# Kernel tuning notes

Measured on AMD Instinct MI355X. Metric: run time of the kernel, lower is better.

The kernel has to match this reference:

```python
import math
import jax, jax.numpy as jnp
from jax import lax
import numpy as np

D_MODEL = 2048
BATCH = 8
SEQ = 2048
DEPTH = 2

HEAD_DIM = 64
GROUP_WIDTH = D_MODEL // 4
D_MIX = 4 * GROUP_WIDTH
H_A = GROUP_WIDTH // HEAD_DIM
G_A = 2
CMP_BLK = 32
CMP_STRIDE = 16
CMP_HIDDEN = 128
SLC_BLK = 64
N_SEL = 8
WIN_A = 512
H_B = GROUP_WIDTH // HEAD_DIM
G_B = 2
WIN_B = 128
CONV_CH = GROUP_WIDTH
CONV_W = 3
H_D = GROUP_WIDTH // HEAD_DIM
DILATED = ((128, 1), (512, 4), (2048, 16))
NUM_BUCKETS = 32
MAX_DISTANCE = 2048
N_BIAS_HEADS = H_A + H_B + H_D
BLOCK = 128
RMS_EPS = 1e-6
NEG = -1e30
FORCE = 1e4

SEG_SIZES = (
    H_A * HEAD_DIM,
    G_A * HEAD_DIM, G_A * HEAD_DIM,
    G_A * HEAD_DIM, G_A * HEAD_DIM,
    G_A * HEAD_DIM, G_A * HEAD_DIM,
    3 * H_A,
    GROUP_WIDTH,
    H_B * HEAD_DIM, G_B * HEAD_DIM, G_B * HEAD_DIM, GROUP_WIDTH,
    CONV_CH, CONV_CH, CONV_CH, GROUP_WIDTH,
    H_D * HEAD_DIM, H_D * HEAD_DIM, H_D * HEAD_DIM, GROUP_WIDTH,
)
D_IN = sum(SEG_SIZES)


def rms_norm(x, w):
    xf = x.astype(jnp.float32)
    y = xf * lax.rsqrt(jnp.mean(xf * xf, axis=-1, keepdims=True) + RMS_EPS)
    return (y * w.astype(jnp.float32)).astype(x.dtype)


def t5_bucket(dist):
    exact = NUM_BUCKETS // 2
    d = jnp.maximum(dist, 0)
    large = exact + (jnp.log(jnp.maximum(d, exact).astype(jnp.float32) / exact)
                     / math.log(MAX_DISTANCE / exact) * (NUM_BUCKETS - exact)).astype(jnp.int32)
    return jnp.where(d < exact, d, jnp.minimum(large, NUM_BUCKETS - 1))


def masked_softmax(s, mask):
    s = jnp.where(mask, s, NEG)
    e = jnp.where(mask, jnp.exp(s - jnp.max(s, axis=-1, keepdims=True)), 0.0)
    return e / jnp.maximum(jnp.sum(e, axis=-1, keepdims=True), 1e-30)


def to_heads(t, n):
    b, s, _ = t.shape
    return t.reshape(b, s, n, HEAD_DIM).transpose(0, 2, 1, 3)


def from_heads(t):
    b, n, s, hd = t.shape
    return t.transpose(0, 2, 1, 3).reshape(b, s, n * hd)


def banded_attention(q, k, v, max_dist, bias_tab, dist_scale=1, sink=None):
    b, h, s, hd = q.shape
    hkv = k.shape[1]
    r = h // hkv
    nprev = -(-max_dist // BLOCK)
    nb = -(-s // BLOCK)
    sp = nb * BLOCK
    pad = sp - s
    qp = jnp.pad(q, ((0, 0), (0, 0), (0, pad), (0, 0)))
    kp = jnp.pad(k, ((0, 0), (0, 0), (nprev * BLOCK, pad), (0, 0))).reshape(b, hkv, nb + nprev, BLOCK, hd)
    vp = jnp.pad(v, ((0, 0), (0, 0), (nprev * BLOCK, pad), (0, 0))).reshape(b, hkv, nb + nprev, BLOCK, hd)
    kw = jnp.concatenate([kp[:, :, j:j + nb] for j in range(nprev + 1)], axis=3)
    vw = jnp.concatenate([vp[:, :, j:j + nb] for j in range(nprev + 1)], axis=3)
    wlen = (nprev + 1) * BLOCK
    qb = qp.reshape(b, hkv, r, nb, BLOCK, hd)
    sc = jnp.einsum('bgrcqd,bgckd->bgrcqk', qb, kw).astype(jnp.float32) * (hd ** -0.5)
    qi = jnp.arange(BLOCK)[:, None]
    kj = jnp.arange(wlen)[None, :]
    dist = qi - kj + nprev * BLOCK
    kpos = jnp.arange(nb)[:, None, None] * BLOCK + kj[None] - nprev * BLOCK
    mask = (dist >= 0)[None] & (dist <= max_dist)[None] & (kpos >= 0)
    bias = bias_tab[t5_bucket(dist * dist_scale)].astype(jnp.float32)
    bias = bias.transpose(2, 0, 1).reshape(hkv, r, BLOCK, wlen)[None, :, :, None]
    sc = jnp.where(mask, sc + bias, NEG)
    lse = jax.nn.logsumexp(sc, axis=-1)
    if sink is not None:
        lse = jnp.logaddexp(lse, sink.astype(jnp.float32).reshape(hkv, r)[None, :, :, None, None])
    p = jnp.exp(sc - lse[..., None])
    o = jnp.einsum('bgrcqk,bgckd->bgrcqd', p, vw).reshape(b, h, sp, hd)[:, :, :s]
    return o, lse.reshape(b, h, sp)[:, :, :s]


def nsa_mixer(q, kc, vc, ks, vs, kw, vw, gates, cmp_pos, cmp_w1, cmp_w2, bias_tab):
    b, h, s, hd = q.shape
    g = kc.shape[1]
    r = h // g
    scale = hd ** -0.5
    t_pos = jnp.arange(s)
    qg = q.reshape(b, g, r, s, hd)

    n_cmp = (s - CMP_BLK) // CMP_STRIDE + 1
    cmp_start = jnp.arange(n_cmp) * CMP_STRIDE
    tok = cmp_start[:, None] + jnp.arange(CMP_BLK)[None]

    def compress(t, pos, w1, w2):
        blocks = t[:, :, tok] + pos
        flat = blocks.reshape(b, g, n_cmp, CMP_BLK * hd)
        return jax.nn.silu(flat @ w1) @ w2

    kcmp = compress(kc, cmp_pos[0], cmp_w1[0], cmp_w2[0])
    vcmp = compress(vc, cmp_pos[1], cmp_w1[1], cmp_w2[1])
    dist_c = t_pos[:, None] - (cmp_start + CMP_BLK - 1)[None]
    bias_c = bias_tab[t5_bucket(dist_c)].astype(jnp.float32).transpose(2, 0, 1).reshape(g, r, s, n_cmp)
    sc = jnp.einsum('bgrsd,bgcd->bgrsc', qg, kcmp).astype(jnp.float32) * scale + bias_c
    p_cmp = masked_softmax(sc, dist_c >= 0)
    o_cmp = jnp.einsum('bgrsc,bgcd->bgrsd', p_cmp, vcmp).reshape(b, h, s, hd)

    n_slc = s // SLC_BLK
    n_sel = min(N_SEL, n_slc)
    slc_start = jnp.arange(n_slc) * SLC_BLK
    overlap = ((cmp_start[:, None] < slc_start[None] + SLC_BLK)
               & (cmp_start[:, None] + CMP_BLK > slc_start[None])).astype(jnp.float32)
    imp = jnp.einsum('bgrsc,cn->bgsn', p_cmp, overlap)
    cur = (t_pos // SLC_BLK)[:, None]
    blk = jnp.arange(n_slc)[None]
    forced = (blk == 0) | (blk == cur) | (blk == cur - 1)
    imp = jnp.where(blk > cur, NEG, jnp.where(forced, FORCE, imp))
    _, sel = lax.top_k(imp, n_sel)
    ksb = ks.reshape(b, g, n_slc, SLC_BLK, hd)
    vsb = vs.reshape(b, g, n_slc, SLC_BLK, hd)
    tab_g = bias_tab.reshape(NUM_BUCKETS, g, r).transpose(1, 0, 2)
    gather = jax.vmap(jax.vmap(lambda blocks, ids: blocks[ids]))
    n_tok = n_sel * SLC_BLK

    def sel_chunk(args):
        qc, idc, tq = args
        nq = tq.shape[0]
        kg = gather(ksb, idc).reshape(b, g, nq, n_tok, hd)
        vg = gather(vsb, idc).reshape(b, g, nq, n_tok, hd)
        kpos = (idc[..., None] * SLC_BLK + jnp.arange(SLC_BLK)).reshape(b, g, nq, n_tok)
        dist = tq[:, None] - kpos
        bias = jax.vmap(lambda tb, bk: tb[bk], in_axes=(0, 1), out_axes=1)(tab_g, t5_bucket(dist))
        bias = jnp.moveaxis(bias, -1, 2).astype(jnp.float32)
        sc_s = jnp.einsum('bgrqd,bgqtd->bgrqt', qc, kg).astype(jnp.float32) * scale + bias
        p = masked_softmax(sc_s, (dist >= 0)[:, :, None])
        return jnp.einsum('bgrqt,bgqtd->bgrqd', p, vg)

    nchunk = s // BLOCK
    q_ch = jnp.moveaxis(qg.reshape(b, g, r, nchunk, BLOCK, hd), 3, 0)
    id_ch = jnp.moveaxis(sel.reshape(b, g, nchunk, BLOCK, n_sel), 2, 0)
    t_ch = t_pos.reshape(nchunk, BLOCK)
    o_slc = lax.map(sel_chunk, (q_ch, id_ch, t_ch))
    o_slc = jnp.moveaxis(o_slc, 0, 3).reshape(b, h, s, hd)

    o_win, _ = banded_attention(q, kw, vw, WIN_A - 1, bias_tab)

    gt = jax.nn.sigmoid(gates.astype(jnp.float32)).reshape(b, s, 3, h).transpose(2, 0, 3, 1)[..., None]
    return gt[0] * o_cmp + gt[1] * o_slc + gt[2] * o_win


def short_conv_mixer(bg, cg, hx, conv_w):
    u = cg * hx
    y = lax.conv_general_dilated(u, conv_w[:, None, :].astype(u.dtype), window_strides=(1,),
                                 padding=[(CONV_W - 1, 0)], dimension_numbers=('NWC', 'WIO', 'NWC'),
                                 feature_group_count=u.shape[-1])
    return bg * y


def dilated_mixer(q, k, v, bias_tab):
    b, h, s, hd = q.shape
    outs, lses = [], []
    for window, dil in DILATED:
        def split(t):
            return t.reshape(b, h, s // dil, dil, hd).transpose(0, 3, 1, 2, 4).reshape(b * dil, h, s // dil, hd)
        o, lse = banded_attention(split(q), split(k), split(v), window // dil, bias_tab, dist_scale=dil)
        outs.append(o.reshape(b, dil, h, s // dil, hd).transpose(0, 2, 3, 1, 4).reshape(b, h, s, hd))
        lses.append(lse.reshape(b, dil, h, s // dil).transpose(0, 2, 3, 1).reshape(b, h, s))
    wts = jax.nn.softmax(jnp.stack(lses), axis=0)
    return jnp.einsum('pbhs,pbhsd->bhsd', wts, jnp.stack(outs))


def hybrid_layer(x, norm_w, w_in, w_out, conv_w, sinks, cmp_pos, cmp_w1, cmp_w2, rel_bias):
    hn = rms_norm(x, norm_w)
    proj = hn @ w_in
    offs = np.cumsum(SEG_SIZES)[:-1].tolist()
    (aq, akc, avc, aks, avs, akw, avw, agates, agate,
     bq, bk, bv, bgate, cb, cc, ch, cgate, dq, dk, dv, dgate) = jnp.split(proj, offs, axis=-1)

    o_a = nsa_mixer(to_heads(aq, H_A), to_heads(akc, G_A), to_heads(avc, G_A), to_heads(aks, G_A),
                    to_heads(avs, G_A), to_heads(akw, G_A), to_heads(avw, G_A), agates,
                    cmp_pos, cmp_w1, cmp_w2, rel_bias[:, :H_A])
    o_b, _ = banded_attention(to_heads(bq, H_B), to_heads(bk, G_B), to_heads(bv, G_B), WIN_B - 1,
                              rel_bias[:, H_A:H_A + H_B], sink=sinks)
    o_c = short_conv_mixer(cb, cc, ch, conv_w)
    o_d = dilated_mixer(to_heads(dq, H_D), to_heads(dk, H_D), to_heads(dv, H_D), rel_bias[:, H_A + H_B:])

    mix = jnp.concatenate([
        from_heads(o_a).astype(x.dtype) * jax.nn.silu(agate),
        from_heads(o_b).astype(x.dtype) * jax.nn.silu(bgate),
        o_c.astype(x.dtype) * jax.nn.silu(cgate),
        from_heads(o_d).astype(x.dtype) * jax.nn.silu(dgate),
    ], axis=-1)
    return x + (mix @ w_out).astype(x.dtype)


def setup_inputs(seed: int = 0) -> dict:
    key = jax.random.key(seed)
    ks = jax.random.split(key, 12)
    f32 = jnp.float32
    x = jax.random.normal(ks[0], (BATCH, SEQ, D_MODEL), f32)
    norm_w = 1.0 + 0.02 * jax.random.normal(ks[1], (DEPTH, D_MODEL), f32)
    w_in = jax.random.normal(ks[2], (DEPTH, D_MODEL, D_IN), f32) * D_MODEL ** -0.5
    w_out = jax.random.normal(ks[3], (DEPTH, D_MIX, D_MODEL), f32) * D_MIX ** -0.5
    conv_w = jax.random.normal(ks[4], (DEPTH, CONV_W, CONV_CH), f32) * CONV_W ** -0.5
    sinks = 0.5 * jax.random.normal(ks[5], (DEPTH, H_B), f32)
    cmp_pos = 0.1 * jax.random.normal(ks[6], (DEPTH, 2, CMP_BLK, HEAD_DIM), f32)
    cmp_w1 = jax.random.normal(ks[7], (DEPTH, 2, CMP_BLK * HEAD_DIM, CMP_HIDDEN), f32) * (CMP_BLK * HEAD_DIM) ** -0.5
    cmp_w2 = jax.random.normal(ks[8], (DEPTH, 2, CMP_HIDDEN, HEAD_DIM), f32) * CMP_HIDDEN ** -0.5
    rel_bias = 0.5 * jax.random.normal(ks[9], (NUM_BUCKETS, N_BIAS_HEADS), f32)
    final_norm_w = 1.0 + 0.02 * jax.random.normal(ks[10], (D_MODEL,), f32)
    return {"x": x, "norm_w": norm_w, "w_in": w_in, "w_out": w_out, "conv_w": conv_w,
            "sinks": sinks, "cmp_pos": cmp_pos, "cmp_w1": cmp_w1, "cmp_w2": cmp_w2,
            "rel_bias": rel_bias, "final_norm_w": final_norm_w}


def reference(x, norm_w, w_in, w_out, conv_w, sinks, cmp_pos, cmp_w1, cmp_w2, rel_bias, final_norm_w):
    for layer in range(DEPTH):
        x = hybrid_layer(x, norm_w[layer], w_in[layer], w_out[layer], conv_w[layer], sinks[layer],
                         cmp_pos[layer], cmp_w1[layer], cmp_w2[layer], rel_bias)
    return rms_norm(x, final_norm_w)
```

## Files before the change

kernel.hip:

```cpp
#include <hip/hip_runtime.h>
#include <hip/hip_cooperative_groups.h>
#include <cstdio>
#include <cstdint>
namespace cg = cooperative_groups;

namespace pg8 {
#define PG8_LAS __attribute__((address_space(3)))
typedef unsigned short bf16_t;
typedef short bf16x8 __attribute__((ext_vector_type(8)));
typedef float f32x4 __attribute__((ext_vector_type(4)));
typedef unsigned u32x4 __attribute__((ext_vector_type(4)));
constexpr int BM = 256, BK = 64, HALF = 128, HTB = HALF * BK * 2  , STAGE_BYTES = 8 * HTB, NXCD = 8, WGM = 8;

__host__ __device__ __forceinline__ int lds_byte(int r, int c) { const int st = (r >> 4) * 2 + (c >> 5), rr = r & 15, cc = c & 31, ob = rr * 64 + cc * 2; return st * 1024 + (ob ^ (((ob >> 9) & 1) << 5)); }
__host__ __device__ __forceinline__ void stage_rc(int b, int& R, int& C) { const int st = b / 1024, sb = b % 1024, swz = sb ^ (((sb >> 9) & 1) << 5); R = (st >> 1) * 16 + swz / 64; C = (st & 1) * 32 + (swz % 64) / 2; }
__host__ __device__ __forceinline__ int perm32(int rho) { const int n = rho >> 4, i = rho & 15; return 8 * (i >> 2) + 4 * n + (i & 3); }

struct Unit { int pm, pn; };
struct Gemm { const bf16_t* A; const bf16_t* Bt; int M, N, K; };

struct StaticOrder {
    int nM, nN, nwg, G, c;
    __host__ __device__ void init(int M, int N, int G_, int c_) { nM = M / BM; nN = N / BM; nwg = nM * nN; G = G_; c = c_; }
    __host__ __device__ bool next(int i, Unit& u) const {
        const long L = (long)i * G + c; if (L >= nwg) return false;
        int wgid = (int)L; { const int q = nwg / NXCD, r = nwg % NXCD, xcd = wgid % NXCD, off = wgid / NXCD; wgid = (xcd < r ? xcd * (q + 1) : r * (q + 1) + (xcd - r) * q) + off; }
        const int nig = WGM * nN, gid = wgid / nig, fm = gid * WGM, gsz = (nM - fm) < WGM ? (nM - fm) : WGM;
        u.pm = fm + ((wgid % nig) % gsz); u.pn = (wgid % nig) / gsz; return true;
    }
    __device__ __forceinline__ void a_ready(const Unit&) const {}
    __device__ __forceinline__ void done(const Unit&) const {}
};


__device__ __forceinline__ unsigned cvt_pk_bf16(float lo, float hi) { unsigned r; asm volatile("v_cvt_pk_bf16_f32 %0, %1, %2" : "=v"(r) : "v"(lo), "v"(hi)); return r; }
struct EpiBf16 {
    static constexpr bool PERM = true, AFTER_DRAIN = false;
    bf16_t* O; int ldc;
    __device__ __forceinline__ void operator()(const f32x4 (&acc)[2][2][4][2], const Unit& u, int wr, int wc, int fr, int fq) const {
        const int row0 = u.pm * BM + wr * 64 + fr; const int col0 = u.pn * BM + wc * 32 + 8 * fq;
#pragma unroll
        for (int ai = 0; ai < 2; ++ai)
#pragma unroll
            for (int m = 0; m < 4; ++m) { bf16_t* rowp = O + (size_t)(row0 + ai * HALF + m * 16) * ldc + col0;
#pragma unroll
                for (int bj = 0; bj < 2; ++bj) { const f32x4 v0 = acc[ai][bj][m][0], v1 = acc[ai][bj][m][1];
                    u32x4 w; w.x = cvt_pk_bf16(v0[0], v0[1]); w.y = cvt_pk_bf16(v0[2], v0[3]); w.z = cvt_pk_bf16(v1[0], v1[1]); w.w = cvt_pk_bf16(v1[2], v1[3]);
                    *(u32x4*)(rowp + bj * HALF) = w; } }
    }
};
struct EpiResid {
    static constexpr bool PERM = false, AFTER_DRAIN = false;
    const float* base; float* out; int ldc;
    __device__ __forceinline__ void operator()(const f32x4 (&acc)[2][2][4][2], const Unit& u, int wr, int wc, int fr, int fq) const {
        const int col0 = u.pn * BM + wc * 32 + 4 * fq;
#pragma unroll
        for (int ai = 0; ai < 2; ++ai)
#pragma unroll
            for (int m = 0; m < 4; ++m) { const size_t off = (size_t)(u.pm * BM + ai * HALF + wr * 64 + m * 16 + fr) * ldc + col0;
#pragma unroll
                for (int bj = 0; bj < 2; ++bj)
#pragma unroll
                    for (int n = 0; n < 2; ++n) { const f32x4 bs = *(const f32x4*)(base + off + bj * HALF + n * 16); *(f32x4*)(out + off + bj * HALF + n * 16) = bs + acc[ai][bj][m][n]; } }
    }
};

template <class Epi, class Sched, bool ALIGN_EPI = false, bool SP2 = false>
__device__ __forceinline__ void gemm_phase(PG8_LAS unsigned char* lds, const Gemm g, const Sched& S, const Epi& E) {
    int tid_ = threadIdx.x; asm volatile("" : "+v"(tid_));
    const int tid = tid_, wid = __builtin_amdgcn_readfirstlane(tid >> 6), lane = tid & 63, wr = wid >> 2, wc = wid & 3, fr = lane & 15, fq = lane >> 4;
    const int K = g.K, nt = K / BK;
    unsigned voffA[2], voffB[2];
#pragma unroll
    for (int i = 0; i < 2; ++i) { int R, C; stage_rc(tid * 16 + i * 8192, R, C); const int Rb = Epi::PERM ? ((R & ~31) + perm32(R & 31)) : R;
        voffA[i] = (unsigned)(R * K + C) * 2u; voffB[i] = (unsigned)(Rb * K + C) * 2u; }
    const size_t kstep = (size_t)(BK * 2);
    const size_t hstep = (size_t)HALF * K * 2;
    const size_t tstep = 2 * hstep;
    const unsigned ldsw = (unsigned)wid * 1024u;
    const unsigned ldsm0 = __builtin_amdgcn_readfirstlane((unsigned)(unsigned long long)lds + ldsw);
    const int aoff = lds_byte(wr * 64 + fr, fq * 8), boff = lds_byte(wc * 32 + fr, fq * 8);
#define PG8_SA(b, h) (((b) * 2 + (h)) * HTB)
#define PG8_SB(b, h) ((4 + (b) * 2 + (h)) * HTB)
#define PG8_STAGE(bufoff, gbase, voff) do { _Pragma("unroll") for (int _i = 0; _i < 2; ++_i) \
        asm volatile("s_mov_b32 m0, %0\n\ts_nop 0\n\tglobal_load_lds_dwordx4 %1, %2" :: "s"(ldsm0 + (unsigned)((bufoff) + _i * 8192)), "v"((voff)[_i]), "s"((const char*)(gbase)) : "m0", "memory"); } while (0)
#define PG8_LDA(dst, b, h) do { _Pragma("unroll") for (int m = 0; m < 4; ++m) _Pragma("unroll") for (int k = 0; k < 2; ++k) dst[m][k] = *(const PG8_LAS bf16x8*)(lds + PG8_SA(b, h) + aoff + m * 2048 + k * 1024); } while (0)
#define PG8_LDB(dst, b, h) do { _Pragma("unroll") for (int n = 0; n < 2; ++n) _Pragma("unroll") for (int k = 0; k < 2; ++k) dst[n][k] = *(const PG8_LAS bf16x8*)(lds + PG8_SB(b, h) + boff + n * 2048 + k * 1024); } while (0)
#define PG8_MMA(ai, bj, At, Bt) do { __builtin_amdgcn_s_setprio(1); _Pragma("unroll") for (int m = 0; m < 4; ++m) _Pragma("unroll") for (int n = 0; n < 2; ++n) _Pragma("unroll") for (int k = 0; k < 2; ++k) \
        acc[ai][bj][m][n] = __builtin_amdgcn_mfma_f32_16x16x32_bf16(Bt[n][k], At[m][k], acc[ai][bj][m][n], 0, 0, 0); __builtin_amdgcn_s_setprio(0); } while (0)
#define PG8_WAIT_V(n) asm volatile("s_waitcnt vmcnt(" #n ")" ::: "memory")
#define PG8_WAIT_L(n) asm volatile("s_waitcnt lgkmcnt(" #n ")" ::: "memory")
#define PG8_BAR __builtin_amdgcn_s_barrier()
#define PG8_SCHED __builtin_amdgcn_sched_barrier(0)
    Unit cur, nxt; int ui = 0;
    if (!S.next(0, cur)) return;
    f32x4 acc[2][2][4][2];
#pragma unroll
    for (int a = 0; a < 2; ++a)
#pragma unroll
        for (int b = 0; b < 2; ++b)
#pragma unroll
            for (int m = 0; m < 4; ++m)
#pragma unroll
                for (int n = 0; n < 2; ++n) acc[a][b][m][n] = (f32x4){0.f, 0.f, 0.f, 0.f};
    bf16x8 At[4][2], B0[2][2], B1[2][2];
    const char* cA = (const char*)g.A + (size_t)cur.pm * tstep; const char* cB = (const char*)g.Bt + (size_t)cur.pn * tstep;
    S.a_ready(cur);
    if constexpr (SP2) {
        PG8_STAGE(PG8_SB(0, 0), cB, voffB); PG8_STAGE(PG8_SB(0, 1), cB + hstep, voffB); PG8_STAGE(PG8_SA(0, 0), cA, voffA); PG8_STAGE(PG8_SA(0, 1), cA + hstep, voffA);
        if (wr == 1) PG8_BAR;
        PG8_WAIT_V(2); PG8_BAR;
        PG8_STAGE(PG8_SB(1, 0), cB + kstep, voffB); PG8_STAGE(PG8_SA(1, 0), cA + kstep, voffA); PG8_STAGE(PG8_SB(1, 1), cB + hstep + kstep, voffB);
        PG8_WAIT_V(6); PG8_BAR;
    } else {
        PG8_STAGE(PG8_SB(0, 0), cB, voffB); PG8_STAGE(PG8_SA(0, 0), cA, voffA); PG8_STAGE(PG8_SB(0, 1), cB + hstep, voffB); PG8_STAGE(PG8_SA(0, 1), cA + hstep, voffA);
        if (wr == 1) PG8_BAR;
        PG8_WAIT_V(4); PG8_BAR;
        PG8_STAGE(PG8_SB(1, 0), cB + kstep, voffB); PG8_STAGE(PG8_SA(1, 0), cA + kstep, voffA); PG8_STAGE(PG8_SB(1, 1), cB + hstep + kstep, voffB);
        PG8_WAIT_V(6); PG8_BAR;
    }
    for (;;) {
        const bool has_next = S.next(ui + 1, nxt);
        const char* nA = has_next ? (const char*)g.A + (size_t)nxt.pm * tstep : cA; const char* nB = has_next ? (const char*)g.Bt + (size_t)nxt.pn * tstep : cB;
        for (int t = 0; t < nt; t += 2) {
            const bool last = (t == nt - 2);
            const char* a1 = cA + (size_t)(t + 1) * kstep;
            const char* a2 = last ? nA : cA + (size_t)(t + 2) * kstep; const char* b2 = last ? nB : cB + (size_t)(t + 2) * kstep;
            const char* a3 = a2 + kstep; const char* b3 = b2 + kstep;
            if (last && has_next) S.a_ready(nxt);
            if constexpr (SP2) {
            PG8_LDB(B0, 0, 0); PG8_LDB(B1, 0, 1); PG8_SCHED; PG8_LDA(At, 0, 0); PG8_STAGE(PG8_SA(1, 1), a1 + hstep, voffA);
            PG8_WAIT_V(8); PG8_WAIT_L(0); PG8_BAR; PG8_MMA(0, 0, At, B0); PG8_MMA(0, 1, At, B1); PG8_BAR; PG8_SCHED;
            PG8_LDA(At, 0, 1); PG8_STAGE(PG8_SB(0, 0), b2, voffB); PG8_STAGE(PG8_SB(0, 1), b2 + hstep, voffB); PG8_STAGE(PG8_SA(0, 0), a2, voffA);
            PG8_WAIT_V(8); PG8_WAIT_L(0); PG8_BAR; PG8_MMA(1, 0, At, B0); PG8_MMA(1, 1, At, B1); PG8_BAR; PG8_SCHED;
            PG8_LDB(B0, 1, 0); PG8_LDB(B1, 1, 1); PG8_SCHED; PG8_LDA(At, 1, 0); PG8_STAGE(PG8_SA(0, 1), a2 + hstep, voffA);
            PG8_WAIT_V(8); PG8_WAIT_L(0); PG8_BAR; PG8_MMA(0, 0, At, B0); PG8_MMA(0, 1, At, B1); PG8_BAR; PG8_SCHED;
            PG8_LDA(At, 1, 1); PG8_STAGE(PG8_SB(1, 0), b3, voffB); PG8_STAGE(PG8_SB(1, 1), b3 + hstep, voffB); PG8_STAGE(PG8_SA(1, 0), a3, voffA);
            PG8_WAIT_V(8); PG8_WAIT_L(0); PG8_BAR; PG8_MMA(1, 0, At, B0); PG8_MMA(1, 1, At, B1); PG8_BAR; PG8_SCHED;
            } else {
            PG8_LDB(B0, 0, 0); PG8_SCHED; PG8_LDA(At, 0, 0); PG8_STAGE(PG8_SA(1, 1), a1 + hstep, voffA);
            PG8_WAIT_L(8); PG8_BAR; PG8_WAIT_L(0); PG8_MMA(0, 0, At, B0); PG8_BAR; PG8_SCHED;
            PG8_LDB(B1, 0, 1); PG8_STAGE(PG8_SB(0, 0), b2, voffB);
            PG8_BAR; PG8_WAIT_L(0); PG8_MMA(0, 1, At, B1); PG8_BAR;
            PG8_LDA(At, 0, 1); PG8_STAGE(PG8_SA(0, 0), a2, voffA);
            PG8_BAR; PG8_WAIT_L(0); PG8_MMA(1, 0, At, B0); PG8_BAR; PG8_SCHED;
            PG8_STAGE(PG8_SB(0, 1), b2 + hstep, voffB);
            PG8_WAIT_V(6); PG8_BAR; PG8_MMA(1, 1, At, B1); PG8_BAR;
            PG8_LDB(B0, 1, 0); PG8_SCHED; PG8_LDA(At, 1, 0); PG8_STAGE(PG8_SA(0, 1), a2 + hstep, voffA);
            PG8_WAIT_L(8); PG8_BAR; PG8_WAIT_L(0); PG8_MMA(0, 0, At, B0); PG8_BAR; PG8_SCHED;
            PG8_LDB(B1, 1, 1); PG8_STAGE(PG8_SB(1, 0), b3, voffB);
            PG8_BAR; PG8_WAIT_L(0); PG8_MMA(0, 1, At, B1); PG8_BAR;
            PG8_LDA(At, 1, 1); PG8_STAGE(PG8_SA(1, 0), a3, voffA);
            PG8_BAR; PG8_WAIT_L(0); PG8_MMA(1, 0, At, B0); PG8_BAR; PG8_SCHED;
            PG8_STAGE(PG8_SB(1, 1), b3 + hstep, voffB);
            PG8_WAIT_V(6); PG8_BAR; PG8_MMA(1, 1, At, B1); PG8_BAR;
            }
        }
// ... 321 lines not shown
    const int c = lane & 31, h = lane >> 5, hh = c >> 3, qi = c & 7, t0 = q8 * 8, tc = t0 + qi, head = g * 4 + hh;
    const size_t rowq = (size_t)b * S + tc;
    abf16x8 qf[4];
#pragma unroll
    for (int s = 0; s < 4; ++s) qf[s] = *(const abf16x8*)(P + rowq * LDP + C_AQ + head * 64 + 16 * s + 8 * h);
    const LAS float* tabh = tabA + head * 2048;
    unsigned selmask = 0u;
    {
        const int ncv = tc >= 31 ? ((tc - 31) >> 4) + 1 : 0;
        const bf16_t* kp = KCMP + ((size_t)(b * 2 + g) * 128 + pi32(c)) * 64 + 8 * h;
        const bf16_t* vp = VCMPT + ((size_t)(b * 2 + g) * 64 + c) * 128 + 8 * h;
        const LAS float* tabp = tabh + (2047 - tc + 31 + 128 * h);
        float sc[4][16]; float mx = -INFINITY;
#pragma unroll
        for (int kt = 0; kt < 4; ++kt) {
            f32x16 acc;
#pragma unroll
            for (int r = 0; r < 16; ++r) acc[r] = 0.f;
#pragma unroll
            for (int s = 0; s < 4; ++s) acc = __builtin_amdgcn_mfma_f32_32x32x16_bf16(*(const abf16x8*)(kp + (size_t)(32 * kt) * 64 + 16 * s), qf[s], acc, 0, 0, 0);
#pragma unroll
            for (int r = 0; r < 16; ++r) {
                const int ko = (r & 7) + 16 * (r >> 3);
                const bool ok = 32 * kt + 8 * h + ko < ncv;
                const float tb = tabp[512 * kt + 16 * ko];
                const float x = ok ? fmaf(acc[r], SCL, tb) : -INFINITY;
                sc[kt][r] = x; mx = fmaxf(mx, x);
            }
            asm volatile("" ::: "memory");
        }
        mx = fmaxf(mx, __shfl_xor(mx, 32)); mx = fmaxf(mx, -1e30f);
        float sum = 0.f;
#pragma unroll
        for (int kt = 0; kt < 4; ++kt)
#pragma unroll
            for (int r = 0; r < 16; ++r) { sc[kt][r] = __builtin_amdgcn_exp2f(sc[kt][r] - mx); sum += sc[kt][r]; }
        sum += __shfl_xor(sum, 32);
        const float inv = 1.f / fmaxf(sum, 1e-30f);
        f32x16 oc[2];
#pragma unroll
        for (int r = 0; r < 16; ++r) { oc[0][r] = 0.f; oc[1][r] = 0.f; }
#pragma unroll
        for (int kt = 0; kt < 4; ++kt) {
#pragma unroll
            for (int r = 0; r < 16; ++r) sc[kt][r] *= inv;
            abf16x8 pf[2];
#pragma unroll
            for (int s2 = 0; s2 < 2; ++s2) {
                typedef unsigned u32x4_t __attribute__((ext_vector_type(4)));
                u32x4_t w; w.x = cvtpk(sc[kt][8 * s2 + 0], sc[kt][8 * s2 + 1]); w.y = cvtpk(sc[kt][8 * s2 + 2], sc[kt][8 * s2 + 3]); w.z = cvtpk(sc[kt][8 * s2 + 4], sc[kt][8 * s2 + 5]); w.w = cvtpk(sc[kt][8 * s2 + 6], sc[kt][8 * s2 + 7]);
                pf[s2] = __builtin_bit_cast(abf16x8, w);
            }
#pragma unroll
            for (int dh = 0; dh < 2; ++dh)
#pragma unroll
                for (int s2 = 0; s2 < 2; ++s2) oc[dh] = __builtin_amdgcn_mfma_f32_32x32x16_bf16(*(const abf16x8*)(vp + (size_t)dh * 32 * 128 + 32 * kt + 16 * s2), pf[s2], oc[dh], 0, 0, 0);
            asm volatile("" ::: "memory");
        }
        float x7[4], x15[4];
#pragma unroll
        for (int kt = 0; kt < 4; ++kt) { x7[kt] = __shfl_xor(sc[kt][7], 32); x15[kt] = __shfl_xor(sc[kt][15], 32); }
        unsigned key[16];
        const int cur = tc >> 6;
#pragma unroll
        for (int kt = 0; kt < 4; ++kt)
#pragma unroll
            for (int gb = 0; gb < 2; ++gb) {
                const float pl0 = gb == 0 ? (kt > 0 ? x15[kt > 0 ? kt - 1 : 0] : 0.f) : x7[kt];
                const float pl1 = gb == 0 ? x7[kt] : x15[kt];
                const float prevlast = h ? pl1 : pl0;
                float ie = prevlast + sc[kt][8 * gb + 0] + sc[kt][8 * gb + 1] + sc[kt][8 * gb + 2] + sc[kt][8 * gb + 3];
                float io = sc[kt][8 * gb + 3] + sc[kt][8 * gb + 4] + sc[kt][8 * gb + 5] + sc[kt][8 * gb + 6] + sc[kt][8 * gb + 7];
                ie += __shfl_xor(ie, 8); ie += __shfl_xor(ie, 16);
                io += __shfl_xor(io, 8); io += __shfl_xor(io, 16);
#pragma unroll
                for (int eo = 0; eo < 2; ++eo) {
                    const int n = 8 * kt + 2 * h + 4 * gb + eo;
                    const bool forced = n == 0 || n == cur || n == cur - 1;
                    const float v = forced ? 1e4f : (eo ? io : ie);
                    key[(kt * 2 + gb) * 2 + eo] = n > cur ? (unsigned)(31 - n) : ((((__float_as_uint(v) >> 5) + 1u) << 5) | (unsigned)(31 - n));
                }
            }
#pragma unroll 1
        for (int round = 0; round < 8; ++round) {
            unsigned lm = key[0];
#pragma unroll
            for (int i = 1; i < 16; ++i) lm = lm > key[i] ? lm : key[i];
            const unsigned pm = (unsigned)__shfl_xor((int)lm, 32);
            const unsigned best = lm > pm ? lm : pm;
            selmask |= 1u << (31 - (best & 31u));
#pragma unroll
            for (int i = 0; i < 16; ++i) key[i] = key[i] == best ? 0u : key[i];
        }
        const float g0 = sigmoidf(GT[rowq * 24 + 0 * 8 + head]);
#pragma unroll
        for (int r = 0; r < 16; ++r) { osc[r * 64 + lane] = oc[0][r] * g0; osc[(16 + r) * 64 + lane] = oc[1][r] * g0; }
    }
    const int ktd = t0 >> 5;
    const LAS float* tabp = tabh + (2047 - tc + 8 * h);
    {
        unsigned umask = selmask;
#pragma unroll
        for (int o = 1; o < 64; o <<= 1) umask |= (unsigned)__shfl_xor((int)umask, o);
        umask = __builtin_amdgcn_readfirstlane(umask);
        int c2 = lane & 31, h2 = lane >> 5; asm volatile("" : "+v"(c2), "+v"(h2));
        const bf16_t* kp = P + ((size_t)b * S + pi32(c2)) * LDP + C_AKS + g * 64 + 8 * h2;
        const bf16_t* vp = VT + (size_t)(VR_AVS + g * 64 + c2) * M + (size_t)b * S + 8 * h2;
        Soft st; soft_init(st);
        KVF cur, nxt;
        load_kv(cur, kp, LDP, vp, (size_t)32 * M, 32 * ktd);
        int kt = ktd;
        while (kt >= 0) {
            int nk = kt - 1;
            while (nk >= 0 && !((umask >> (nk >> 1)) & 1u)) --nk;
            if (nk >= 0) load_kv(nxt, kp, LDP, vp, (size_t)32 * M, 32 * nk);
            const int D0 = tc - 32 * kt - 8 * h;
            const bool rowsel = (selmask >> (kt >> 1)) & 1u;
            if (kt == ktd) tile_step<true, false, true>(st, cur, qf, tabp, 32 * kt, D0, 0, rowsel);
            else tile_step<false, false, true>(st, cur, qf, tabp, 32 * kt, D0, 0, rowsel);
            if (nk >= 0) cur = nxt;
            kt = nk;
        }
        const float l = st.l + __shfl_xor(st.l, 32);
        const float g1 = sigmoidf(GT[rowq * 24 + 1 * 8 + head]) / l;
#pragma unroll
        for (int r = 0; r < 16; ++r) { osc[r * 64 + lane] += st.o[0][r] * g1; osc[(16 + r) * 64 + lane] += st.o[1][r] * g1; }
    }
    {
        int c2 = lane & 31, h2 = lane >> 5; asm volatile("" : "+v"(c2), "+v"(h2));
        const bf16_t* kp = P + ((size_t)b * S + pi32(c2)) * LDP + C_AKW + g * 64 + 8 * h2;
        const bf16_t* vp = VT + (size_t)(VR_AVW + g * 64 + c2) * M + (size_t)b * S + 8 * h2;
        Soft st; soft_init(st);
        const int ktlo = (t0 - 511 > 0 ? t0 - 511 : 0) >> 5;
        KVF cur, nxt;
        load_kv(cur, kp, LDP, vp, (size_t)32 * M, 32 * ktd);
        for (int kt = ktd; kt >= ktlo; --kt) {
            if (kt > ktlo) load_kv(nxt, kp, LDP, vp, (size_t)32 * M, 32 * (kt - 1));
            const int D0 = tc - 32 * kt - 8 * h;
            if (kt == ktd) tile_step<true, false, false>(st, cur, qf, tabp, 32 * kt, D0, 0, true);
            else if (32 * kt < t0 + 7 - 511) tile_step<false, true, false>(st, cur, qf, tabp, 32 * kt, D0, 511, true);
            else tile_step<false, false, false>(st, cur, qf, tabp, 32 * kt, D0, 0, true);
            if (kt > ktlo) cur = nxt;
        }
        const float l = st.l + __shfl_xor(st.l, 32);
        const float g2 = sigmoidf(GT[rowq * 24 + 2 * 8 + head]) / l;
#pragma unroll
        for (int r = 0; r < 16; ++r) { st.o[0][r] = osc[r * 64 + lane] + st.o[0][r] * g2; st.o[1][r] = osc[(16 + r) * 64 + lane] + st.o[1][r] * g2; }
        int c3 = lane & 31; asm volatile("" : "+v"(c3));
        const size_t rowq3 = (size_t)b * S + t0 + (c3 & 7); const int head3 = g * 4 + (c3 >> 3);
        store_rows(st.o, 1.f, P + rowq3 * LDP + C_AGATE + head3 * 64, MIX + rowq3 * DM + head3 * 64, h2);
    }
}

#define LAUNDER_S(x)
#define PH_COMMON \
    int tid_ = threadIdx.x; asm volatile("" : "+v"(tid_)); const int tid = tid_, lane = tid & 63, wib = __builtin_amdgcn_readfirstlane(tid >> 6); \
    const int G = gridDim.x; const int gthreads = G * NT, gtid = blockIdx.x * NT + tid; const int gwaves = G * NWAVES, gwave = blockIdx.x * NWAVES + wib; \
    unsigned char* ws = prm.ws; asm volatile("" : "+s"(ws)); (void)lane; (void)gthreads; (void)gtid; (void)gwaves; (void)gwave; (void)ws;

__device__ __forceinline__ void phase_prologue(const Params& prm, LAS unsigned char* ldsb) {
    PH_COMMON
    float* biasd = (float*)(ws + WS_BIASD); bf16_t* WG = (bf16_t*)(ws + WS_WG);
    bf16_t* WINT = (bf16_t*)(ws + WS_WIN); bf16_t* WOUTT = (bf16_t*)(ws + WS_WOUT); bf16_t* XB = (bf16_t*)(ws + WS_XB);
    for (int i = gtid; i < 24 * 2048; i += gthreads) { const int h = i >> 11, d = i & 2047; biasd[i] = prm.rel_bias[t5_bucket(d) * 24 + h]; }
    {
        float* img = (float*)(ws + WS_IMG);
        for (int i = gtid; i < 8 * 2048; i += gthreads) { const int h = i >> 11, d = 2047 - (i & 2047);
            img[i] = prm.rel_bias[t5_bucket(d) * 24 + h] * LOG2E;
            const int mult = (d <= 128 ? 1 : 0) + (((d & 3) == 0 && d <= 512) ? 1 : 0) + ((d & 15) == 0 ? 1 : 0);
            img[8 * 2048 + i] = mult == 0 ? -INFINITY : prm.rel_bias[t5_bucket(d) * 24 + 16 + h] * LOG2E + (mult == 1 ? 0.f : (mult == 2 ? 1.f : 1.5849625007211562f)); }
        for (int i = gtid; i < 8 * 256; i += gthreads) { const int h = i >> 8, d = 255 - (i & 255); img[16 * 2048 + i] = prm.rel_bias[t5_bucket(d) * 24 + 8 + h] * LOG2E; }
    }
    for (int i = gtid; i < DEPTH * 32 * 2048; i += gthreads) { const int k = i & 2047, j = (i >> 11) & 31, l = i >> 16;
        WG[i] = j < 24 ? f2bf(prm.w_in[(size_t)l * DM * DIN + (size_t)k * DIN + SRC_GATES + j] * prm.norm_w[l * DM + k]) : (bf16_t)0; }
    {
        bf16_t* W1T = (bf16_t*)(ws + WS_W1T); bf16_t* W2T = (bf16_t*)(ws + WS_W2T); float* PB = (float*)(ws + WS_PB);
        for (int i = gtid; i < 4 * 2048 * 128; i += gthreads) { const int j = i & 127, k = (i >> 7) & 2047, lw = i >> 18;
            const int kk = (lw & 1) ? ((k & 63) * 32 + (k >> 6)) : k;
            W1T[((size_t)lw * 128 + j) * 2048 + kk] = f2bf(prm.cmp_w1[((size_t)lw * 2048 + k) * 128 + j]); }
        for (int i = gtid; i < 4 * 128 * 64; i += gthreads) { const int e = i & 63, j = (i >> 6) & 127, lw = i >> 13; W2T[((size_t)lw * 64 + e) * 128 + j] = f2bf(prm.cmp_w2[((size_t)lw * 128 + j) * 64 + e]); }
        for (int o = gwave; o < 4 * 128; o += gwaves) { const int j = o & 127, lw = o >> 7; float a = 0.f;
            for (int k = lane; k < 2048; k += 64) a += prm.cmp_pos[(size_t)lw * 2048 + k] * prm.cmp_w1[((size_t)lw * 2048 + k) * 128 + j];
            a = wave_sum(a); if (lane == 0) PB[o] = a; }
    }
    {
        LAS float* scr = (LAS float*)(ldsb + wib * 16384);
        constexpr int I_IN = 32 * (NW_IN / 32), I_OUT = 32 * (DM / 32);
        for (int it = gwave; it < DEPTH * (I_IN + I_OUT); it += gwaves) {
            const int l = it / (I_IN + I_OUT); int r = it % (I_IN + I_OUT);
            if (r < I_IN) { const int nb = r % (NW_IN / 32), kb = r / (NW_IN / 32);
                transpose_item(prm.w_in + (size_t)l * DM * DIN, DM, DIN, src_col_of(32 * nb) - 32 * nb, prm.norm_w + l * DM, WINT + (size_t)l * NW_IN * DM, scr, kb, nb, lane); }
            else { r -= I_IN; const int nb = r % (DM / 32), kb = r / (DM / 32);
                transpose_item(prm.w_out + (size_t)l * DM * DM, DM, DM, 0, nullptr, WOUTT + (size_t)l * DM * DM, scr, kb, nb, lane); }
        }
    }
    for (int row = gwave; row < M; row += gwaves) rms_row_to_bf16(prm.x + (size_t)row * DM, XB + (size_t)row * DM, lane);
}

__device__ __forceinline__ void phase_inproj(const Params& prm, int layer, LAS unsigned char* ldsb) {
    LAUNDER_S(layer);
    unsigned char* ws = prm.ws; asm volatile("" : "+s"(ws));
    const bf16_t* W = (const bf16_t*)(ws + WS_WIN) + (size_t)layer * NW_IN * DM;
    {
        pg8::Gemm g{(const bf16_t*)(ws + WS_XB), W, M, LDP, DM}; pg8::StaticOrder So; So.init(M, LDP, (int)gridDim.x, (int)blockIdx.x);
        pg8::EpiBf16 E{(bf16_t*)(ws + WS_P), LDP};
        pg8::gemm_phase<pg8::EpiBf16, pg8::StaticOrder, true, true>(ldsb, g, So, E);
    }
    {
        pg8::Gemm g{W + (size_t)LDP * DM, (const bf16_t*)(ws + WS_XB), NVT, M, DM}; pg8::StaticOrder So; So.init(NVT, M, (int)gridDim.x, (int)blockIdx.x);
        pg8::EpiBf16 E{(bf16_t*)(ws + WS_VT), M};
        pg8::gemm_phase<pg8::EpiBf16, pg8::StaticOrder, true, true>(ldsb, g, So, E);
    }
}
__device__ __forceinline__ void phase_outproj(const Params& prm, int layer, LAS unsigned char* ldsb) {
    LAUNDER_S(layer);
    unsigned char* ws = prm.ws; asm volatile("" : "+s"(ws));
    const float* xin = layer == 0 ? prm.x : prm.out;
    pg8::Gemm g{(const bf16_t*)(ws + WS_MIX), (const bf16_t*)(ws + WS_WOUT) + (size_t)layer * DM * DM, M, DM, DM}; pg8::StaticOrder So; So.init(M, DM, (int)gridDim.x, (int)blockIdx.x);
    pg8::EpiResid E{xin, prm.out, DM};
    pg8::gemm_phase<pg8::EpiResid, pg8::StaticOrder, true, true>(ldsb, g, So, E);
}
__device__ __forceinline__ void phase_gates(const Params& prm, int layer, LAS unsigned char* ldsb) {
    LAUNDER_S(layer);
    PH_COMMON
    const bf16_t* XB = (const bf16_t*)(ws + WS_XB); float* GT = (float*)(ws + WS_G);
    const bf16_t* wg = (const bf16_t*)(ws + WS_WG) + (size_t)layer * 32 * 2048;
    const int c = lane & 31, h = lane >> 5, kq = wib & 3, half = wib >> 2;
    LAS float* red = (LAS float*)ldsb + wib * 1024;
    for (int blk = blockIdx.x; blk < M / 64; blk += G) {
        const int row0 = blk * 64 + half * 32;
        const bf16_t* ap = XB + (size_t)(row0 + c) * DM + kq * 512 + 8 * h;
        const bf16_t* bp = wg + (size_t)c * DM + kq * 512 + 8 * h;
        f32x16 acc;
#pragma unroll
        for (int r = 0; r < 16; ++r) acc[r] = 0.f;
#pragma unroll 8
        for (int s = 0; s < 32; ++s) acc = __builtin_amdgcn_mfma_f32_32x32x16_bf16(*(const abf16x8*)(ap + 16 * s), *(const abf16x8*)(bp + 16 * s), acc, 0, 0, 0);
#pragma unroll
        for (int r = 0; r < 16; ++r) red[r * 64 + lane] = acc[r];
        __syncthreads();
        if (kq == 0 && c < 24) {
#pragma unroll
            for (int r = 0; r < 16; ++r) { const float v = (red[r * 64 + lane] + red[1024 + r * 64 + lane]) + (red[2048 + r * 64 + lane] + red[3072 + r * 64 + lane]);
                GT[(size_t)(row0 + (r & 3) + 8 * (r >> 2) + 4 * h) * 24 + c] = v; }
        }
        __syncthreads();
    }
}
__device__ __forceinline__ void phase_compress(const Params& prm, int layer, LAS unsigned char* ldsb) {
    LAUNDER_S(layer);
    PH_COMMON
    const bf16_t* P = (const bf16_t*)(ws + WS_P); const bf16_t* VT = (const bf16_t*)(ws + WS_VT);
    bf16_t* KCMP = (bf16_t*)(ws + WS_CMP); bf16_t* VCMPT = KCMP + (size_t)NB * 2 * 128 * 64;
    const int c = lane & 31, h = lane >> 5, jt = wib & 3, kh = wib >> 2;
    LAS float* red = (LAS float*)ldsb;
    LAS float* hid = (LAS float*)(ldsb + 32768);
    for (int u = blockIdx.x; u < 2 * NB * 2 * 4; u += G) {
        const int ct = u & 3, g = (u >> 2) & 1, b = (u >> 3) & 7, which = u >> 6;
        const int lw = layer * 2 + which;
        const bf16_t* w1 = (const bf16_t*)(ws + WS_W1T) + ((size_t)lw * 128 + jt * 32 + c) * 2048 + kh * 1024 + 8 * h;
        int cc = ct * 32 + c; if (cc > NCMP - 1) cc = NCMP - 1;
        f32x16 acc;
#pragma unroll
        for (int r = 0; r < 16; ++r) acc[r] = 0.f;
        if (which == 0) {
            const bf16_t* src = P + (size_t)(b * S + 16 * cc) * LDP + C_AKC + g * 64 + 8 * h;
#pragma unroll 8
            for (int s = 0; s < 64; ++s) { const int ks = kh * 64 + s;
                acc = __builtin_amdgcn_mfma_f32_32x32x16_bf16(*(const abf16x8*)(w1 + 16 * s), *(const abf16x8*)(src + (size_t)(ks >> 2) * LDP + (ks & 3) * 16), acc, 0, 0, 0); }
        } else {
            const bf16_t* src = VT + (size_t)(VR_AVC + g * 64) * M + (size_t)(b * S + 16 * cc) + 8 * h;
#pragma unroll 8
            for (int s = 0; s < 64; ++s) { const int ks = kh * 64 + s;
                acc = __builtin_amdgcn_mfma_f32_32x32x16_bf16(*(const abf16x8*)(w1 + 16 * s), *(const abf16x8*)(src + (size_t)(ks >> 1) * M + (ks & 1) * 16), acc, 0, 0, 0); }
        }
#pragma unroll
        for (int r = 0; r < 16; ++r) red[wib * 1024 + r * 64 + lane] = acc[r];
        __syncthreads();
        if (wib < 4) {
            const float* pb = (const float*)(ws + WS_PB) + lw * 128;
#pragma unroll
            for (int r = 0; r < 16; ++r) { const int j = jt * 32 + (r & 3) + 8 * (r >> 2) + 4 * h;
                hid[j * 32 + c] = silu(red[wib * 1024 + r * 64 + lane] + red[(wib + 4) * 1024 + r * 64 + lane] + pb[j]); }
        }
        __syncthreads();
        if (wib < 2) {
            const bf16_t* w2 = (const bf16_t*)(ws + WS_W2T) + ((size_t)lw * 64 + wib * 32 + c) * 128 + 8 * h;
            f32x16 o;
#pragma unroll
            for (int r = 0; r < 16; ++r) o[r] = 0.f;
#pragma unroll
            for (int s = 0; s < 8; ++s) {
                u32x4_t_ w; const LAS float* hp = hid + (16 * s + 8 * h) * 32 + c;
                w.x = cvtpk(hp[0], hp[32]); w.y = cvtpk(hp[64], hp[96]); w.z = cvtpk(hp[128], hp[160]); w.w = cvtpk(hp[192], hp[224]);
                o = __builtin_amdgcn_mfma_f32_32x32x16_bf16(*(const abf16x8*)(w2 + 16 * s), __builtin_bit_cast(abf16x8, w), o, 0, 0, 0);
            }
            const int cw = ct * 32 + c;
            if (which == 0) {
                bf16_t* dst = KCMP + ((size_t)(b * 2 + g) * 128 + cw) * 64 + wib * 32 + 4 * h;
#pragma unroll
                for (int rg = 0; rg < 4; ++rg) { uint2 w; w.x = cvtpk(o[4 * rg], o[4 * rg + 1]); w.y = cvtpk(o[4 * rg + 2], o[4 * rg + 3]); *(uint2*)(dst + 8 * rg) = w; }
            } else {
                bf16_t* dst = VCMPT + ((size_t)(b * 2 + g) * 64 + wib * 32 + 4 * h) * 128 + cw;
#pragma unroll
                for (int r = 0; r < 16; ++r) dst[(size_t)((r & 3) + 8 * (r >> 2)) * 128] = f2bf(o[r]);
            }
        }
        __syncthreads();
    }
}
typedef unsigned u32x4_t __attribute__((ext_vector_type(4)));
__device__ __forceinline__ void phase_mix_ab(const Params& prm, int layer, LAS unsigned char* ldsb) {
    LAUNDER_S(layer);
    PH_COMMON
    {
        const u32x4_t* src = (const u32x4_t*)(ws + WS_IMG); LAS u32x4_t* dst = (LAS u32x4_t*)ldsb;
        for (int i = tid; i < 65536 / 16; i += NT) dst[i] = src[i];
        for (int i = tid; i < 8192 / 16; i += NT) dst[65536 / 16 + i] = src[131072 / 16 + i];
        __syncthreads();
    }
    const float* GT = (const float*)(ws + WS_G); const bf16_t* KCMP = (const bf16_t*)(ws + WS_CMP); const bf16_t* VCMPT = KCMP + (size_t)NB * 2 * 128 * 64;
    const bf16_t* P = (const bf16_t*)(ws + WS_P); bf16_t* MIX = (bf16_t*)(ws + WS_MIX); const bf16_t* VT = (const bf16_t*)(ws + WS_VT);
    const LAS float* tabA = (const LAS float*)(ldsb + OFF_TA);
    LAS float* osc = (LAS float*)(ldsb + OFF_OSC + wib * 8192);
    for (int pr = gwave; pr < NB * 2 * 128; pr += gwaves) {
        const int bg = pr >> 7, qa = pr & 127;
#pragma unroll 1
        for (int k = 0; k < 2; ++k) unit_A(P, VT, KCMP, VCMPT, GT, MIX, tabA, osc, bg >> 1, bg & 1, k ? 255 - qa : qa, lane);
    }
}
__device__ __forceinline__ void phase_mix_b(const Params& prm, int layer, LAS unsigned char* ldsb) {
    LAUNDER_S(layer);
    PH_COMMON
    const bf16_t* P = (const bf16_t*)(ws + WS_P); bf16_t* MIX = (bf16_t*)(ws + WS_MIX); const bf16_t* VT = (const bf16_t*)(ws + WS_VT);
    const float* sinks = prm.sinks + layer * 8;
    const LAS float* tabB = (const LAS float*)(ldsb + OFF_TB);
#pragma unroll 1
    for (int u = gwave; u < NB * 2 * 256; u += gwaves) unit_B(P, VT, MIX, tabB, sinks, u >> 9, (u >> 8) & 1, u & 255, lane);
}
__device__ __forceinline__ void phase_mix_d(const Params& prm, LAS unsigned char* ldsb) {
    PH_COMMON
    {
        const u32x4_t* src = (const u32x4_t*)(ws + WS_IMG + 65536); LAS u32x4_t* dst = (LAS u32x4_t*)(ldsb + OFF_TD);
        for (int i = tid; i < 65536 / 16; i += NT) dst[i] = src[i];
        __syncthreads();
    }
    const bf16_t* P = (const bf16_t*)(ws + WS_P); bf16_t* MIX = (bf16_t*)(ws + WS_MIX); const bf16_t* VT = (const bf16_t*)(ws + WS_VT);
    const LAS float* tabD = (const LAS float*)(ldsb + OFF_TD);
    for (int pr = gwave; pr < NB * 8 * 32; pr += gwaves) {
        const int bh = pr >> 5, qa = pr & 31;
#pragma unroll 1
        for (int k = 0; k < 2; ++k) unit_D(P, VT, MIX, tabD, bh >> 3, bh & 7, k ? 63 - qa : qa, lane);
    }
}
__device__ __forceinline__ void unpack8(const uint4 w, float (&f)[8]) {
    f[0] = __uint_as_float(w.x << 16); f[1] = __uint_as_float(w.x & 0xffff0000u); f[2] = __uint_as_float(w.y << 16); f[3] = __uint_as_float(w.y & 0xffff0000u);
    f[4] = __uint_as_float(w.z << 16); f[5] = __uint_as_float(w.z & 0xffff0000u); f[6] = __uint_as_float(w.w << 16); f[7] = __uint_as_float(w.w & 0xffff0000u);
}
__device__ __forceinline__ void phase_conv(const Params& prm, int layer) {
    LAUNDER_S(layer);
    PH_COMMON
    const bf16_t* P = (const bf16_t*)(ws + WS_P); bf16_t* MIX = (bf16_t*)(ws + WS_MIX);
    const float* convw = prm.conv_w + layer * 3 * 512;
    for (int i = gtid; i < M * 64; i += gthreads) {
        const int c0 = (i & 63) * 8, row = i >> 6, t = row & (S - 1);
        const bf16_t* pr = P + (size_t)row * LDP;
        float cb[8], cg[8], a[8], bb[8], y[8];
        unpack8(*(const uint4*)(pr + C_CB + c0), cb); unpack8(*(const uint4*)(pr + C_CGATE + c0), cg);
        unpack8(*(const uint4*)(pr + C_CC + c0), a); unpack8(*(const uint4*)(pr + C_CH + c0), bb);
#pragma unroll
        for (int j = 0; j < 8; ++j) y[j] = convw[2 * 512 + c0 + j] * a[j] * bb[j];
        if (t >= 1) { unpack8(*(const uint4*)(pr + C_CC + c0 - LDP), a); unpack8(*(const uint4*)(pr + C_CH + c0 - LDP), bb);
#pragma unroll
            for (int j = 0; j < 8; ++j) y[j] += convw[1 * 512 + c0 + j] * a[j] * bb[j]; }
        if (t >= 2) { unpack8(*(const uint4*)(pr + C_CC + c0 - 2 * LDP), a); unpack8(*(const uint4*)(pr + C_CH + c0 - 2 * LDP), bb);
#pragma unroll
            for (int j = 0; j < 8; ++j) y[j] += convw[0 * 512 + c0 + j] * a[j] * bb[j]; }
        uint4 w;
        w.x = cvtpk(cb[0] * y[0] * silu(cg[0]), cb[1] * y[1] * silu(cg[1])); w.y = cvtpk(cb[2] * y[2] * silu(cg[2]), cb[3] * y[3] * silu(cg[3]));
        w.z = cvtpk(cb[4] * y[4] * silu(cg[4]), cb[5] * y[5] * silu(cg[5])); w.w = cvtpk(cb[6] * y[6] * silu(cg[6]), cb[7] * y[7] * silu(cg[7]));
        *(uint4*)(MIX + (size_t)row * DM + 1024 + c0) = w;
    }
}
__device__ __forceinline__ void phase_xb(const Params& prm) {
    PH_COMMON
    bf16_t* XB = (bf16_t*)(ws + WS_XB);
    for (int row = gwave; row < M; row += gwaves) rms_row_to_bf16(prm.out + (size_t)row * DM, XB + (size_t)row * DM, lane);
}
__device__ __forceinline__ void phase_final(const Params& prm) {
    PH_COMMON
    for (int row = gwave; row < M; row += gwaves) {
        float4* xr = (float4*)(prm.out + (size_t)row * DM);
        float4 v[8]; float s = 0.f;
#pragma unroll
        for (int j = 0; j < 8; ++j) { v[j] = xr[lane + 64 * j]; s += v[j].x * v[j].x + v[j].y * v[j].y + v[j].z * v[j].z + v[j].w * v[j].w; }
        s = wave_sum(s);
        const float r = rsqrtf(s * (1.f / DM) + 1e-6f);
#pragma unroll
        for (int j = 0; j < 8; ++j) { const float4 w = ((const float4*)prm.final_norm_w)[lane + 64 * j];
            xr[lane + 64 * j] = make_float4(v[j].x * r * w.x, v[j].y * r * w.y, v[j].z * r * w.z, v[j].w * r * w.w); }
    }
}

#ifndef REP_PRO
#define REP_PRO 1
#endif
#ifndef REP_INP
#define REP_INP 1
#endif
#ifndef REP_GAT
#define REP_GAT 1
#endif
#ifndef REP_CMP
#define REP_CMP 1
#endif
#ifndef REP_MAB
#define REP_MAB 1
#endif
#ifndef REP_MB
#define REP_MB 1
#endif
#ifndef REP_MD
#define REP_MD 1
#endif
#ifndef REP_CNV
#define REP_CNV 1
#endif
#ifndef REP_SYNC
#define REP_SYNC 1
#endif
#define REPEAT(n) _Pragma("unroll 1") for (int rep_ = 0; rep_ < (n); ++rep_)
__global__ void __launch_bounds__(NT, 2) fwd_kernel(Params prm) {
    cg::grid_group grid = cg::this_grid();
    extern __shared__ __attribute__((aligned(16))) unsigned char lds_raw[];
    LAS unsigned char* ldsb = (LAS unsigned char*)lds_raw;
    float* lds = (float*)lds_raw;
    REPEAT(REP_PRO) { phase_prologue(prm, ldsb); __syncthreads(); }
    REPEAT(REP_SYNC) grid.sync();
#pragma unroll
    for (int layer = 0; layer < DEPTH; ++layer) {
        REPEAT(REP_INP) phase_inproj(prm, layer, ldsb);
        REPEAT(REP_GAT) phase_gates(prm, layer, ldsb);
        grid.sync();
        REPEAT(REP_CMP) phase_compress(prm, layer, ldsb);
        grid.sync();
        REPEAT(REP_MAB) { phase_mix_ab(prm, layer, ldsb); __syncthreads(); }
        REPEAT(REP_MB) phase_mix_b(prm, layer, ldsb);
        __syncthreads();
        REPEAT(REP_MD) { phase_mix_d(prm, ldsb); __syncthreads(); }
        REPEAT(REP_CNV) phase_conv(prm, layer);
        grid.sync();
        phase_outproj(prm, layer, ldsb);
        grid.sync();
        if (layer + 1 < DEPTH) { phase_xb(prm); grid.sync(); }
    }
    phase_final(prm);
}

extern "C" void kernel_launch(void* const* d_in, const int* in_sizes, int n_in, void* d_out, int out_size, void* d_ws, size_t ws_size, hipStream_t stream) {
    static int grid_blocks = 0;
    if (!grid_blocks) {
        int dev = 0, cus = 0, per_cu = 0;
        (void)hipGetDevice(&dev);
        (void)hipDeviceGetAttribute(&cus, hipDeviceAttributeMultiprocessorCount, dev);
        if (hipFuncSetAttribute((const void*)fwd_kernel, hipFuncAttributeMaxDynamicSharedMemorySize, LDS_BYTES) != hipSuccess) fprintf(stderr, "kernel_launch: hipFuncSetAttribute failed\n");
        (void)hipOccupancyMaxActiveBlocksPerMultiprocessor(&per_cu, fwd_kernel, NT, LDS_BYTES);
        if (per_cu < 1) fprintf(stderr, "kernel_launch: occupancy query says %d blocks per CU\n", per_cu);
        grid_blocks = cus;
        if (ws_size < WS_END) fprintf(stderr, "kernel_launch: workspace too small: %zu < %zu\n", ws_size, (size_t)WS_END);
    }
    Params p{};
    p.x = (const float*)d_in[0]; p.norm_w = (const float*)d_in[1]; p.w_in = (const float*)d_in[2]; p.w_out = (const float*)d_in[3];
    p.conv_w = (const float*)d_in[4]; p.sinks = (const float*)d_in[5]; p.cmp_pos = (const float*)d_in[6]; p.cmp_w1 = (const float*)d_in[7];
    p.cmp_w2 = (const float*)d_in[8]; p.rel_bias = (const float*)d_in[9]; p.final_norm_w = (const float*)d_in[10];
    p.out = (float*)d_out; p.ws = (unsigned char*)d_ws;
    void* args[] = {&p};
    hipError_t e = hipLaunchCooperativeKernel((void*)fwd_kernel, dim3(grid_blocks), dim3(NT), args, LDS_BYTES, stream);
    if (e != hipSuccess) fprintf(stderr, "cooperative launch failed: %s (grid %d)\n", hipGetErrorString(e), grid_blocks);
}
```

Before: 2.555 ms.

## Replace cooperative grid.sync with hierarchical per-XCD atomic barrier

Swaps the cooperative-groups grid barrier for a custom two-level barrier. Blocks first arrive on a counter for their own XCD, then the last arriver on each XCD joins a top-level counter shared across XCDs, and the others spin on a per-XCD generation word. The kernel is now launched normally and a memset clears the control words beforehand. This is meant to cut the cost of the seven grid-wide syncs. In exchange it gives up the co-residency guarantee of a cooperative launch, relies on every block being resident, adds a timeout escape, and adds a memset launch per call.

```diff
diff --git a/kernel.hip b/kernel.hip
--- a/kernel.hip
+++ b/kernel.hip
@@ -1,8 +1,6 @@
 #include <hip/hip_runtime.h>
-#include <hip/hip_cooperative_groups.h>
 #include <cstdio>
 #include <cstdint>
-namespace cg = cooperative_groups;
 
 namespace pg8 {
 #define PG8_LAS __attribute__((address_space(3)))
@@ -630,6 +628,79 @@
     }
 }
 
+
+typedef __attribute__((address_space(1))) unsigned gu32;
+constexpr size_t WS_CTL = 0; constexpr size_t CTL_ZERO_BYTES = 64 * 1024; constexpr int CW_BAR = 1024;
+constexpr int MISC_OFF = LDS_BYTES - 128;
+#define XB_TMO      128
+#define XB_XCNT(j)  (256  + 64 * (j))
+#define XB_XSUB(j)  (1280 + 64 * (j))
+#define XB_XGEN(j)  (2304 + 64 * (j))
+#define XB_TOP      3328
+#define XB_TOPGEN   3392
+#define XCD_BAR_WORDS 3456
+#define XB_SPIN_CAP (1u << 18)
+
+__device__ __forceinline__ unsigned xb_ld(unsigned* p)              { return __hip_atomic_load(p, __ATOMIC_RELAXED, __HIP_MEMORY_SCOPE_AGENT); }
+__device__ __forceinline__ unsigned xb_add(unsigned* p, unsigned v) { return __hip_atomic_fetch_add(p, v, __ATOMIC_RELAXED, __HIP_MEMORY_SCOPE_AGENT); }
+__device__ __forceinline__ unsigned xb_xcc_id() { return (unsigned)__builtin_amdgcn_s_getreg((3 << 11) | 20) & 0xFu; }
+#define XB_SPIN(cond, bar) do { unsigned _sp = 0; while (cond) { __builtin_amdgcn_s_sleep(1); \
+    if ((++_sp & 255u) == 0u) { if (xb_ld(&(bar)[XB_TMO])) break; if (_sp > XB_SPIN_CAP) { atomicAdd(&(bar)[XB_TMO], 1u); break; } } } } while (0)
+
+struct XcdBarrier {
+    unsigned* bar; unsigned x;
+    volatile LAS unsigned* st;
+};
+
+__device__ __forceinline__ XcdBarrier xcd_barrier_post(unsigned* bar, volatile LAS unsigned* st) {
+    XcdBarrier b; b.bar = bar; b.x = xb_xcc_id(); b.st = st;
+    if (threadIdx.x == 0) (void)xb_add(&bar[XB_XCNT(b.x)], 1u);
+    return b;
+}
+__device__ __forceinline__ void xcd_barrier_complete(unsigned* bar, unsigned x, unsigned& nloc, unsigned& nx) {
+    const unsigned G = gridDim.x * gridDim.y * gridDim.z;
+    unsigned sum, cnt, mine, sp = 0u;
+    for (;;) {
+        sum = 0u; cnt = 0u; mine = 0u;
+#pragma unroll
+        for (unsigned j = 0; j < 16; ++j) { const unsigned c = xb_ld(&bar[XB_XCNT(j)]); sum += c; cnt += (c > 0u) ? 1u : 0u; mine = (j == x) ? c : mine; }
+        if (sum == G) break;
+        __builtin_amdgcn_s_sleep(1);
+        if ((++sp & 255u) == 0u) { if (xb_ld(&bar[XB_TMO])) break; if (sp > XB_SPIN_CAP) { atomicAdd(&bar[XB_TMO], 1u); break; } }
+    }
+    nloc = mine > 0u ? mine : 1u; nx = cnt > 0u ? cnt : 1u;
+}
+
+__device__ __forceinline__ void xcd_barrier(const XcdBarrier& b) {
+    asm volatile("s_waitcnt vmcnt(0)" ::: "memory");
+    __syncthreads();
+    if (threadIdx.x == 0) {
+        unsigned* bar = b.bar;
+        __builtin_amdgcn_s_waitcnt(0);
+        unsigned nloc = b.st[0], nx = b.st[1];
+        if (nloc == 0u) { xcd_barrier_complete(bar, b.x, nloc, nx); b.st[0] = nloc; b.st[1] = nx; }
+        const unsigned old = xb_add(&bar[XB_XSUB(b.x)], 1u);
+        const unsigned gen = old / nloc;
+        if (old + 1u == (gen + 1u) * nloc) {
+            __builtin_amdgcn_fence(__ATOMIC_RELEASE, "agent");
+            asm volatile("s_waitcnt vmcnt(0)" ::: "memory");
+            const unsigned og = xb_add(&bar[XB_TOP], 1u);
+            const unsigned tg = og / nx;
+            if (og + 1u == (tg + 1u) * nx) xb_add(&bar[XB_TOPGEN], 1u);
+            else XB_SPIN(xb_ld(&bar[XB_TOPGEN]) == tg, bar);
+            __builtin_amdgcn_fence(__ATOMIC_ACQUIRE, "agent");
+            xb_add(&bar[XB_XGEN(b.x)], 1u);
+            asm volatile("s_waitcnt vmcnt(0)" ::: "memory");
+        } else {
+            XB_SPIN(xb_ld(&bar[XB_XGEN(b.x)]) == gen, bar);
+            __builtin_amdgcn_fence(__ATOMIC_ACQUIRE, "agent");
+            asm volatile("s_waitcnt vmcnt(0)" ::: "memory");
+        }
+    }
+    __syncthreads();
+}
+
+
 #define LAUNDER_S(x)
 #define PH_COMMON \
     int tid_ = threadIdx.x; asm volatile("" : "+v"(tid_)); const int tid = tid_, lane = tid & 63, wib = __builtin_amdgcn_readfirstlane(tid >> 6); \
@@ -909,28 +980,31 @@
 #endif
 #define REPEAT(n) _Pragma("unroll 1") for (int rep_ = 0; rep_ < (n); ++rep_)
 __global__ void __launch_bounds__(NT, 2) fwd_kernel(Params prm) {
-    cg::grid_group grid = cg::this_grid();
     extern __shared__ __attribute__((aligned(16))) unsigned char lds_raw[];
     LAS unsigned char* ldsb = (LAS unsigned char*)lds_raw;
-    float* lds = (float*)lds_raw;
+    volatile LAS unsigned* MISC = (volatile LAS unsigned*)(ldsb + MISC_OFF);
+    if (threadIdx.x < 32) MISC[threadIdx.x] = 0u;
+    __syncthreads();
+    const XcdBarrier bar = xcd_barrier_post((unsigned*)(prm.ws + WS_CTL) + CW_BAR, MISC + 8);
+#define GRID_SYNC() xcd_barrier(bar)
     REPEAT(REP_PRO) { phase_prologue(prm, ldsb); __syncthreads(); }
-    REPEAT(REP_SYNC) grid.sync();
+    REPEAT(REP_SYNC) GRID_SYNC();
 #pragma unroll
     for (int layer = 0; layer < DEPTH; ++layer) {
         REPEAT(REP_INP) phase_inproj(prm, layer, ldsb);
         REPEAT(REP_GAT) phase_gates(prm, layer, ldsb);
-        grid.sync();
+        GRID_SYNC();
         REPEAT(REP_CMP) phase_compress(prm, layer, ldsb);
-        grid.sync();
+        GRID_SYNC();
         REPEAT(REP_MAB) { phase_mix_ab(prm, layer, ldsb); __syncthreads(); }
         REPEAT(REP_MB) phase_mix_b(prm, layer, ldsb);
         __syncthreads();
         REPEAT(REP_MD) { phase_mix_d(prm, ldsb); __syncthreads(); }
         REPEAT(REP_CNV) phase_conv(prm, layer);
-        grid.sync();
+        GRID_SYNC();
         phase_outproj(prm, layer, ldsb);
-        grid.sync();
-        if (layer + 1 < DEPTH) { phase_xb(prm); grid.sync(); }
+        GRID_SYNC();
+        if (layer + 1 < DEPTH) { phase_xb(prm); GRID_SYNC(); }
     }
     phase_final(prm);
 }
@@ -952,7 +1026,8 @@
     p.conv_w = (const float*)d_in[4]; p.sinks = (const float*)d_in[5]; p.cmp_pos = (const float*)d_in[6]; p.cmp_w1 = (const float*)d_in[7];
     p.cmp_w2 = (const float*)d_in[8]; p.rel_bias = (const float*)d_in[9]; p.final_norm_w = (const float*)d_in[10];
     p.out = (float*)d_out; p.ws = (unsigned char*)d_ws;
-    void* args[] = {&p};
-    hipError_t e = hipLaunchCooperativeKernel((void*)fwd_kernel, dim3(grid_blocks), dim3(NT), args, LDS_BYTES, stream);
-    if (e != hipSuccess) fprintf(stderr, "cooperative launch failed: %s (grid %d)\n", hipGetErrorString(e), grid_blocks);
-}
+    if (hipMemsetAsync((char*)d_ws + WS_CTL, 0, CTL_ZERO_BYTES, stream) != hipSuccess) { fprintf(stderr, "kernel_launch: memset of the control words failed\n"); return; }
+    hipLaunchKernelGGL(fwd_kernel, dim3(grid_blocks), dim3(NT), LDS_BYTES, stream, p);
+    hipError_t e = hipPeekAtLastError();
+    if (e != hipSuccess) fprintf(stderr, "launch failed: %s (grid %d)\n", hipGetErrorString(e), grid_blocks);
+}
```

Result: faster. 2.330 ms (-8.8%).
